# Optimization experiments

Measured on AMD Instinct MI355X. Metric: run time of the kernel, lower is better.

Reference implementation:

```python
"""One inference step of a hybrid causal decoder trunk (parallel head groups, Hymba-style).

Each layer computes
  x += 0.5 * SwiGLU_1(RMSNorm(x))
  x += W_out [ ConvGroup(h) ; PoolGroup(h) ],  h = RMSNorm(x),  z = h W_in + b_in
  x += 0.5 * SwiGLU_2(RMSNorm(x))
and the trunk ends with one final RMSNorm.

The two head groups are:
  ConvGroup (Conformer convolution module): z[:, :C]*sigmoid(z[:, C:2C]) (GLU) -> causal depthwise conv over positions (width 31)
      -> LayerNorm over channels -> swish. Its second pointwise projection is W_out's conv rows.
  PoolGroup (PoolFormer multi-scale): 4 channel groups, trailing mean over 2/4/8/16 positions (cumulative-sum form,
      divided by the number of existing positions) minus the token -> per-group linear map -> per-channel scale.

16 learned meta tokens are prepended to each prompt sequence (positions 0..15) and dropped from y_prompt.

Inputs:
  x_prompt   (BATCH, SEQ, D_MODEL)          prompt tokens, positions 16..SEQ+15
  x_sample   (DEC_BATCH, DEC_SEQ, D_MODEL)  new tokens at positions PAST_LEN..PAST_LEN+DEC_SEQ-1
  state_conv (DEPTH, DEC_BATCH, 30, C_CONV) last 30 GLU outputs (depthwise conv inputs)
  state_pool (DEPTH, DEC_BATCH, 15, C_POOL) last 15 pooling-group inputs
  weights (per-layer ones have a leading DEPTH axis).

Output tuple:
  (y_prompt        (BATCH, SEQ, D_MODEL),
   y_sample        (DEC_BATCH, DEC_SEQ, D_MODEL),
   new_conv_prompt (DEPTH, BATCH, 30, C_CONV),
   new_pool_prompt (DEPTH, BATCH, 15, C_POOL),
   new_conv_sample (DEPTH, DEC_BATCH, 30, C_CONV),
   new_pool_sample (DEPTH, DEC_BATCH, 15, C_POOL))
"""
import jax, jax.numpy as jnp
from jax import lax

D_MODEL = 1024
BATCH = 8
SEQ = 2048
DEPTH = 1
DEC_BATCH = 128
DEC_SEQ = 4
PAST_LEN = 16384

N_META = 16
MIX_WIDTH = D_MODEL
C_CONV = MIX_WIDTH // 2
C_POOL = MIX_WIDTH - C_CONV
CONV_WIDTH = 31
CONV_HIST = CONV_WIDTH - 1
POOL_WINDOWS = (2, 4, 8, 16)
N_POOL_GROUPS = len(POOL_WINDOWS)
POOL_GROUP = C_POOL // N_POOL_GROUPS
POOL_HIST = max(POOL_WINDOWS) - 1
D_IN = 2 * C_CONV + C_POOL
D_FF = ((8 * D_MODEL // 3 + 127) // 128) * 128
EPS = 1e-6


def rmsnorm(x, g):
    xf = x.astype(jnp.float32)
    y = xf * lax.rsqrt(jnp.mean(xf * xf, axis=-1, keepdims=True) + EPS)
    return (y * g.astype(jnp.float32)).astype(x.dtype)


def layernorm(x, g, b):
    xf = x.astype(jnp.float32)
    mu = jnp.mean(xf, axis=-1, keepdims=True)
    xc = xf - mu
    var = jnp.mean(xc * xc, axis=-1, keepdims=True)
    y = xc * lax.rsqrt(var + EPS) * g.astype(jnp.float32) + b.astype(jnp.float32)
    return y.astype(x.dtype)


def swiglu(x, wg, wu, wd):
    return (jax.nn.silu(x @ wg) * (x @ wu)) @ wd


def depthwise_causal_conv(u_ext, w, b):
    out = lax.conv_general_dilated(
        u_ext, w.astype(u_ext.dtype)[:, None, :], window_strides=(1,), padding="VALID",
        dimension_numbers=("NWC", "WIO", "NWC"), feature_group_count=u_ext.shape[-1])
    return out + b.astype(u_ext.dtype)


def multiscale_pool(p_ext, pos0, w_lin, scale):
    bsz, L, _ = p_ext.shape
    T = L - POOL_HIST
    pf = p_ext.astype(jnp.float32)
    cs = jnp.concatenate([jnp.zeros_like(pf[:, :1]), jnp.cumsum(pf, axis=1)], axis=1)
    end = cs[:, POOL_HIST + 1:]
    pos = pos0 + jnp.arange(T)
    means = []
    for g, w in enumerate(POOL_WINDOWS):
        sl = slice(g * POOL_GROUP, (g + 1) * POOL_GROUP)
        start = cs[:, POOL_HIST + 1 - w: POOL_HIST + 1 - w + T, sl]
        cnt = jnp.minimum(pos + 1, w).astype(jnp.float32)[None, :, None]
        means.append((end[..., sl] - start) / cnt)
    d = jnp.concatenate(means, axis=-1) - pf[:, POOL_HIST:]
    d = d.reshape(bsz, T, N_POOL_GROUPS, POOL_GROUP)
    y = jnp.einsum("btgc,gcd->btgd", d, w_lin.astype(jnp.float32)).reshape(bsz, T, C_POOL)
    return (y * scale.astype(jnp.float32)).astype(p_ext.dtype)


def hybrid_layer(x, conv_prev, pool_prev, pos0,
                 g1, w1g, w1u, w1d, gm, w_in, b_in, w_dw, b_dw, ln_g, ln_b,
                 w_pool, pool_scale, w_out, b_out, g2, w2g, w2u, w2d):
    x = x + 0.5 * swiglu(rmsnorm(x, g1), w1g, w1u, w1d)
    h = rmsnorm(x, gm)
    z = h @ w_in + b_in
    u = z[..., :C_CONV] * jax.nn.sigmoid(z[..., C_CONV:2 * C_CONV])
    p_in = z[..., 2 * C_CONV:]
    u_ext = jnp.concatenate([conv_prev.astype(u.dtype), u], axis=1)
    c = depthwise_causal_conv(u_ext, w_dw, b_dw)
    c = jax.nn.silu(layernorm(c, ln_g, ln_b))
    p_ext = jnp.concatenate([pool_prev.astype(p_in.dtype), p_in], axis=1)
    q = multiscale_pool(p_ext, pos0, w_pool, pool_scale)
    x = x + jnp.concatenate([c, q], axis=-1) @ w_out + b_out
    x = x + 0.5 * swiglu(rmsnorm(x, g2), w2g, w2u, w2d)
    return x, u_ext[:, -CONV_HIST:], p_ext[:, -POOL_HIST:]


def setup_inputs(seed: int = 0) -> dict:
    key = jax.random.key(seed)
    ks = jax.random.split(key, 24)
    n = jax.random.normal
    f = jnp.float32

    def gain(k, shape):
        return 1.0 + 0.05 * n(k, shape, f)

    return {
        "x_prompt": n(ks[0], (BATCH, SEQ, D_MODEL), f),
        "x_sample": n(ks[1], (DEC_BATCH, DEC_SEQ, D_MODEL), f),
        "state_conv": 0.5 * n(ks[2], (DEPTH, DEC_BATCH, CONV_HIST, C_CONV), f),
        "state_pool": n(ks[3], (DEPTH, DEC_BATCH, POOL_HIST, C_POOL), f),
        "meta_tokens": n(ks[4], (N_META, D_MODEL), f),
        "norm_ffn1": gain(ks[5], (DEPTH, D_MODEL)),
        "w_ffn1_gate": n(ks[6], (DEPTH, D_MODEL, D_FF), f) * D_MODEL ** -0.5,
        "w_ffn1_up": n(ks[7], (DEPTH, D_MODEL, D_FF), f) * D_MODEL ** -0.5,
        "w_ffn1_down": n(ks[8], (DEPTH, D_FF, D_MODEL), f) * D_FF ** -0.5,
        "norm_mix": gain(ks[9], (DEPTH, D_MODEL)),
        "w_in": n(ks[10], (DEPTH, D_MODEL, D_IN), f) * D_MODEL ** -0.5,
        "b_in": 0.02 * n(ks[11], (DEPTH, D_IN), f),
        "w_dw": n(ks[12], (DEPTH, CONV_WIDTH, C_CONV), f) * CONV_WIDTH ** -0.5,
        "b_dw": 0.02 * n(ks[13], (DEPTH, C_CONV), f),
        "ln_conv_g": gain(ks[14], (DEPTH, C_CONV)),
        "ln_conv_b": 0.02 * n(ks[15], (DEPTH, C_CONV), f),
        "w_pool": n(ks[16], (DEPTH, N_POOL_GROUPS, POOL_GROUP, POOL_GROUP), f) * POOL_GROUP ** -0.5,
        "pool_scale": gain(ks[17], (DEPTH, C_POOL)),
        "w_out": n(ks[18], (DEPTH, MIX_WIDTH, D_MODEL), f) * MIX_WIDTH ** -0.5,
        "b_out": 0.02 * n(ks[19], (DEPTH, D_MODEL), f),
        "norm_ffn2": gain(ks[20], (DEPTH, D_MODEL)),
        "w_ffn2_gate": n(ks[21], (DEPTH, D_MODEL, D_FF), f) * D_MODEL ** -0.5,
        "w_ffn2_up": n(ks[22], (DEPTH, D_MODEL, D_FF), f) * D_MODEL ** -0.5,
        "w_ffn2_down": n(ks[23], (DEPTH, D_FF, D_MODEL), f) * D_FF ** -0.5,
        "norm_final": gain(jax.random.fold_in(key, 99), (D_MODEL,)),
    }


def reference(x_prompt, x_sample, state_conv, state_pool, meta_tokens,
              norm_ffn1, w_ffn1_gate, w_ffn1_up, w_ffn1_down,
              norm_mix, w_in, b_in, w_dw, b_dw, ln_conv_g, ln_conv_b,
              w_pool, pool_scale, w_out, b_out,
              norm_ffn2, w_ffn2_gate, w_ffn2_up, w_ffn2_down, norm_final):
    bsz = x_prompt.shape[0]
    meta = jnp.broadcast_to(meta_tokens.astype(x_prompt.dtype)[None], (bsz, N_META, D_MODEL))
    xp = jnp.concatenate([meta, x_prompt], axis=1)
    xs = x_sample
    conv_p, pool_p, conv_s, pool_s = [], [], [], []
    for l in range(DEPTH):
        params = (norm_ffn1[l], w_ffn1_gate[l], w_ffn1_up[l], w_ffn1_down[l],
                  norm_mix[l], w_in[l], b_in[l], w_dw[l], b_dw[l], ln_conv_g[l], ln_conv_b[l],
                  w_pool[l], pool_scale[l], w_out[l], b_out[l],
                  norm_ffn2[l], w_ffn2_gate[l], w_ffn2_up[l], w_ffn2_down[l])
        zc = jnp.zeros((bsz, CONV_HIST, C_CONV), xp.dtype)
        zp = jnp.zeros((bsz, POOL_HIST, C_POOL), xp.dtype)
        xp, cpn, ppn = hybrid_layer(xp, zc, zp, 0, *params)
        xs, csn, psn = hybrid_layer(xs, state_conv[l], state_pool[l], PAST_LEN, *params)
        conv_p.append(cpn)
        pool_p.append(ppn)
        conv_s.append(csn)
        pool_s.append(psn)
    y_prompt = rmsnorm(xp, norm_final)[:, N_META:]
    y_sample = rmsnorm(xs, norm_final)
    new_conv_prompt = jnp.stack(conv_p, axis=0)
    new_pool_prompt = jnp.stack(pool_p, axis=0)
    new_conv_sample = jnp.stack(conv_s, axis=0)
    new_pool_sample = jnp.stack(pool_s, axis=0)
    return (y_prompt, y_sample, new_conv_prompt, new_pool_prompt, new_conv_sample, new_pool_sample)
```

## Files before the change

### kernel.hip

```cpp
#include <hip/hip_runtime.h>
#include <hip/hip_cooperative_groups.h>
#include <cstdio>
#include <cstdint>
namespace cg = cooperative_groups;

#ifndef MK_N_LAUNCHES
#define MK_N_LAUNCHES 1
#endif

#define LAS __attribute__((address_space(3)))
typedef unsigned short bf16_t;
typedef short bf16x8 __attribute__((ext_vector_type(8)));
typedef float f32x4 __attribute__((ext_vector_type(4)));
typedef unsigned u32x4 __attribute__((ext_vector_type(4)));
typedef unsigned u32x2 __attribute__((ext_vector_type(2)));

constexpr int D = 1024, FF = 2816, NB = 8, NMETA = 16, SEQ = 2048, TP = NMETA + SEQ  , MPR = NB * TP  ;
constexpr int NSB = 128, TS = 4, MSA = NSB * TS  , M = MPR + MSA  , MP = 17152  ;
constexpr int CC = 512, CPL = 512, DIN = 1536, CW = 31, CH = 30, PH = 15, PG = 128;
constexpr float EPS = 1e-6f;
constexpr int PAST_LEN = 16384;

constexpr size_t MiB = 1u << 20;
constexpr size_t WS_CTL = 0, CTL_ZERO_BYTES = 64 * 1024;
// ... 16 lines not shown
struct Unit { int pm, pn; };
struct Gemm { const bf16_t* A; const bf16_t* Bt; int M, N, K; };

struct StaticOrder {
    int nM, nN, nwg, G, c;
    __device__ void init(int M_, int N_, int G_, int c_) { nM = M_ / BM; nN = N_ / BM; nwg = nM * nN; G = G_; c = c_; }
    __device__ bool next(int i, Unit& u) const {
        const long L = (long)i * G + c; if (L >= nwg) return false;
        int wgid = (int)L; { const int q = nwg / NXCD, r = nwg % NXCD, xcd = wgid % NXCD, off = wgid / NXCD; wgid = (xcd < r ? xcd * (q + 1) : r * (q + 1) + (xcd - r) * q) + off; }
        const int nig = WGM * nN, gid = wgid / nig, fm = gid * WGM, gsz = (nM - fm) < WGM ? (nM - fm) : WGM;
        u.pm = fm + ((wgid % nig) % gsz); u.pn = (wgid % nig) / gsz; return true;
    }
    __device__ __forceinline__ void a_ready(const Unit&) const {}
    __device__ __forceinline__ void done(const Unit&) const {}
};

__device__ __forceinline__ unsigned cvt_pk_bf16(float lo, float hi) { unsigned r; asm volatile("v_cvt_pk_bf16_f32 %0, %1, %2" : "=v"(r) : "v"(lo), "v"(hi)); return r; }
__device__ __forceinline__ float sigmoidf_(float x) { return __builtin_amdgcn_rcpf(1.0f + __builtin_amdgcn_exp2f(-1.44269504089f * x)); }

__device__ __forceinline__ float row_rs(const float* ssq, int row, int fq) {
    const f32x4 p = *(const f32x4*)(ssq + (size_t)row * 16 + 4 * fq);
    float s = (p.x + p.y) + (p.z + p.w);
    s += __shfl_xor(s, 16); s += __shfl_xor(s, 32);
    return __builtin_amdgcn_rsqf(s * (1.0f / D) + EPS);
}


template <bool SCALE> struct EpiSwiglu {
    static constexpr bool PERM = true, AFTER_DRAIN = false;
    bf16_t* O; const float* ssq;
    __device__ __forceinline__ void operator()(const f32x4 (&acc)[2][2][4][2], const Unit& u, int wr, int wc, int fr, int fq) const {
        const int row0 = u.pm * BM + wr * 64 + fr, col0 = u.pn * HALF + wc * 32 + 8 * fq;
#pragma unroll
        for (int ai = 0; ai < 2; ++ai)
#pragma unroll
            for (int m = 0; m < 4; ++m) {
                const int row = row0 + ai * HALF + m * 16;
                float r = 1.0f; if (SCALE) r = row_rs(ssq, row, fq);
                unsigned w[4];
#pragma unroll
                for (int n = 0; n < 2; ++n) {
                    f32x4 g = acc[ai][0][m][n], up = acc[ai][1][m][n];
                    if (SCALE) { g = g * r; up = up * r; }
                    float v[4];
#pragma unroll
                    for (int j = 0; j < 4; ++j) v[j] = g[j] * sigmoidf_(g[j]) * up[j];
                    w[2 * n] = cvt_pk_bf16(v[0], v[1]); w[2 * n + 1] = cvt_pk_bf16(v[2], v[3]);
                }
                *(u32x4*)(O + (size_t)row * FF + col0) = (u32x4){w[0], w[1], w[2], w[3]};
            }
    }
};

template <bool BIAS, bool WRITE_XB> struct EpiResid {
    static constexpr bool PERM = false, AFTER_DRAIN = false;
    float* X; bf16_t* XB; float* ssq; const float* bias; float alpha;
    __device__ __forceinline__ void operator()(const f32x4 (&acc)[2][2][4][2], const Unit& u, int wr, int wc, int fr, int fq) const {
        const int row0 = u.pm * BM + wr * 64 + fr, col0 = u.pn * BM + wc * 32 + 4 * fq;
        f32x4 bv[2][2];
#pragma unroll
        for (int bj = 0; bj < 2; ++bj)
#pragma unroll
            for (int n = 0; n < 2; ++n) bv[bj][n] = BIAS ? *(const f32x4*)(bias + col0 + bj * HALF + n * 16) : (f32x4){0.f, 0.f, 0.f, 0.f};
#pragma unroll
        for (int ai = 0; ai < 2; ++ai)
#pragma unroll
            for (int m = 0; m < 4; ++m) {
                const int row = row0 + ai * HALF + m * 16; const size_t off = (size_t)row * D + col0; float s = 0.f;
#pragma unroll
                for (int bj = 0; bj < 2; ++bj)
#pragma unroll
                    for (int n = 0; n < 2; ++n) {
                        f32x4 x = *(const f32x4*)(X + off + bj * HALF + n * 16);
                        x = x + acc[ai][bj][m][n] * alpha + bv[bj][n];
                        *(f32x4*)(X + off + bj * HALF + n * 16) = x;
                        s += (x[0] * x[0] + x[1] * x[1]) + (x[2] * x[2] + x[3] * x[3]);
                        if (WRITE_XB) *(u32x2*)(XB + off + bj * HALF + n * 16) = (u32x2){cvt_pk_bf16(x[0], x[1]), cvt_pk_bf16(x[2], x[3])};
                    }
                s += __shfl_xor(s, 16); s += __shfl_xor(s, 32);
                if (fq == 0) ssq[(size_t)row * 16 + u.pn * 4 + wc] = s;
                asm volatile("" ::: "memory");
            }
    }
};

struct EpiWin {
    static constexpr bool PERM = true, AFTER_DRAIN = false;
    bf16_t* UP; const float* ssq; const float* bin;
    __device__ __forceinline__ void operator()(const f32x4 (&acc)[2][2][4][2], const Unit& u, int wr, int wc, int fr, int fq) const {
        const int row0 = u.pm * BM + wr * 64 + fr, cc0 = wc * 32 + 8 * fq;
        if (u.pn < 4) {
            f32x4 ba[2], bg[2];
#pragma unroll
            for (int n = 0; n < 2; ++n) { ba[n] = *(const f32x4*)(bin + u.pn * HALF + cc0 + 4 * n); bg[n] = *(const f32x4*)(bin + CC + u.pn * HALF + cc0 + 4 * n); }
#pragma unroll
            for (int ai = 0; ai < 2; ++ai)
#pragma unroll
                for (int m = 0; m < 4; ++m) {
                    const int row = row0 + ai * HALF + m * 16; const float r = row_rs(ssq, row, fq);
                    unsigned w[4];
#pragma unroll
                    for (int n = 0; n < 2; ++n) {
                        const f32x4 a = acc[ai][0][m][n] * r + ba[n], g = acc[ai][1][m][n] * r + bg[n];
                        float v[4];
#pragma unroll
                        for (int j = 0; j < 4; ++j) v[j] = a[j] * sigmoidf_(g[j]);
                        w[2 * n] = cvt_pk_bf16(v[0], v[1]); w[2 * n + 1] = cvt_pk_bf16(v[2], v[3]);
                    }
                    *(u32x4*)(UP + (size_t)row * 1024 + u.pn * HALF + cc0) = (u32x4){w[0], w[1], w[2], w[3]};
                }
        } else {
            const int zc0 = 1024 + (u.pn - 4) * BM + cc0, oc0 = CC + (u.pn - 4) * BM + cc0;
            f32x4 bz[2][2];
#pragma unroll
            for (int bj = 0; bj < 2; ++bj)
#pragma unroll
                for (int n = 0; n < 2; ++n) bz[bj][n] = *(const f32x4*)(bin + zc0 + bj * HALF + 4 * n);
#pragma unroll
            for (int ai = 0; ai < 2; ++ai)
#pragma unroll
                for (int m = 0; m < 4; ++m) {
                    const int row = row0 + ai * HALF + m * 16; const float r = row_rs(ssq, row, fq);
#pragma unroll
                    for (int bj = 0; bj < 2; ++bj) {
                        const f32x4 v0 = acc[ai][bj][m][0] * r + bz[bj][0], v1 = acc[ai][bj][m][1] * r + bz[bj][1];
                        *(u32x4*)(UP + (size_t)row * 1024 + oc0 + bj * HALF) = (u32x4){cvt_pk_bf16(v0[0], v0[1]), cvt_pk_bf16(v0[2], v0[3]), cvt_pk_bf16(v1[0], v1[1]), cvt_pk_bf16(v1[2], v1[3])};
// ... 162 lines not shown
    return b;
}
__device__ __forceinline__ void xcd_barrier_complete(unsigned* bar, unsigned x, unsigned& nloc, unsigned& nx) {
    const unsigned G = gridDim.x * gridDim.y * gridDim.z;
    unsigned sum, cnt, mine, sp = 0u;
    for (;;) {
        sum = 0u; cnt = 0u; mine = 0u;
#pragma unroll
        for (unsigned j = 0; j < 16; ++j) { const unsigned c = xb_ld(&bar[XB_XCNT(j)]); sum += c; cnt += (c > 0u) ? 1u : 0u; mine = (j == x) ? c : mine; }
        if (sum == G) break;
        __builtin_amdgcn_s_sleep(1);
        if ((++sp & 255u) == 0u) { if (xb_ld(&bar[XB_TMO])) break; if (sp > XB_SPIN_CAP) { atomicAdd(&bar[XB_TMO], 1u); break; } }
    }
    nloc = mine > 0u ? mine : 1u; nx = cnt > 0u ? cnt : 1u;
}
__device__ __forceinline__ void xcd_barrier(const XcdBarrier& b) {
    asm volatile("s_waitcnt vmcnt(0)" ::: "memory");
    __syncthreads();
    if (threadIdx.x == 0) {
        unsigned* bar = b.bar;
        __builtin_amdgcn_s_waitcnt(0);
        unsigned nloc = b.st[0], nx = b.st[1];
        if (nloc == 0u) { xcd_barrier_complete(bar, b.x, nloc, nx); b.st[0] = nloc; b.st[1] = nx; }
        const unsigned old = xb_add(&bar[XB_XSUB(b.x)], 1u);
        const unsigned gen = old / nloc;
        if (old + 1u == (gen + 1u) * nloc) {
            __builtin_amdgcn_fence(__ATOMIC_RELEASE, "agent");
            asm volatile("s_waitcnt vmcnt(0)" ::: "memory");
            const unsigned og = xb_add(&bar[XB_TOP], 1u);
            const unsigned tg = og / nx;
            if (og + 1u == (tg + 1u) * nx) xb_add(&bar[XB_TOPGEN], 1u);
            else XB_SPIN(xb_ld(&bar[XB_TOPGEN]) == tg, bar);
            __builtin_amdgcn_fence(__ATOMIC_ACQUIRE, "agent");
            xb_add(&bar[XB_XGEN(b.x)], 1u);
            asm volatile("s_waitcnt vmcnt(0)" ::: "memory");
        } else {
            XB_SPIN(xb_ld(&bar[XB_XGEN(b.x)]) == gen, bar);
            __builtin_amdgcn_fence(__ATOMIC_ACQUIRE, "agent");
            asm volatile("s_waitcnt vmcnt(0)" ::: "memory");
        }
    }
    __syncthreads();
}

struct Args {
    const float* in[25];
    float* out; unsigned char* ws;
    int ph_lo, ph_hi, use_cg, pad;
};
enum { I_XP = 0, I_XS, I_SC, I_SP, I_META, I_G1, I_W1G, I_W1U, I_W1D, I_GM, I_WIN, I_BIN, I_WDW, I_BDW, I_LNG, I_LNB, I_WPOOL, I_PSCALE, I_WOUT, I_BOUT, I_G2, I_W2G, I_W2U, I_W2D, I_GF };
constexpr size_t O_YP = 0, O_YS = (size_t)NB * SEQ * D, O_CP = O_YS + (size_t)MSA * D, O_PP = O_CP + (size_t)NB * CH * CC, O_CS = O_PP + (size_t)NB * PH * CPL, O_PS = O_CS + (size_t)NSB * CH * CC, O_END = O_PS + (size_t)NSB * PH * CPL;

__device__ __forceinline__ void transpose_item(const float* W, int K, int N, const float* gain, bf16_t* WT, int dest_row0, int k0, int n0, LAS float* scr, int lane) {
#pragma unroll 8
    for (int i = 0; i < 32; ++i) { const int kk = 2 * i + (lane >> 5); float v = W[(size_t)(k0 + kk) * N + n0 + (lane & 31)]; if (gain) v *= gain[k0 + kk]; scr[kk * 33 + (lane & 31)] = v; }
    asm volatile("s_waitcnt lgkmcnt(0)" ::: "memory");
    const int c = lane & 7;
#pragma unroll
    for (int j = 0; j < 4; ++j) { const int n = (lane >> 3) + 8 * j; const LAS float* s = scr + (8 * c) * 33 + n;
        u32x4 o; o.x = pk2(s[0 * 33], s[1 * 33]); o.y = pk2(s[2 * 33], s[3 * 33]); o.z = pk2(s[4 * 33], s[5 * 33]); o.w = pk2(s[6 * 33], s[7 * 33]);
        *(u32x4*)(WT + (size_t)(dest_row0 + n) * K + k0 + 8 * c) = o; }
    asm volatile("s_waitcnt lgkmcnt(0)" ::: "memory");
}

__device__ __forceinline__ const float* x0_row(const Args& a, int row) {
    if (row < MPR) { const int b = row / TP, t = row - b * TP; return t < NMETA ? a.in[I_META] + (size_t)t * D : a.in[I_XP] + ((size_t)b * SEQ + (t - NMETA)) * D; }
    return a.in[I_XS] + (size_t)(row - MPR) * D;
}

__device__ __forceinline__ void prep_phase(const Args& a, LAS unsigned char* lds, int gw, int NGW, int wave, int lane) {
    unsigned char* ws = a.ws;
    LAS float* scr = (LAS float*)(lds + wave * 16384);
    constexpr int I_FFN_GU = (D / 64) * (FF / 32);
    constexpr int I_FFN_D = (FF / 64) * (D / 32);
    constexpr int I_WIN_ = (D / 64) * (DIN / 32);
    constexpr int I_WOUT_ = (CC / 64) * (D / 32);
    constexpr int NITEMS = 6 * I_FFN_GU + I_WIN_ + I_WOUT_;
    static_assert(I_FFN_GU == I_FFN_D, "items");
    for (int it = gw; it < NITEMS; it += NGW) {
        int r = it;
        if (r < 6 * I_FFN_GU) {
            const int which = r / I_FFN_GU; r -= which * I_FFN_GU;
            const int ffn = which / 3, part = which % 3;
            if (part < 2) {
                const float* W = a.in[(ffn ? I_W2G : I_W1G) + part]; const float* gain = a.in[ffn ? I_G2 : I_G1];
                bf16_t* WT = (bf16_t*)(ws + (ffn ? WS_W2C : WS_W1C));
                const int nblk = FF / 32, kb = r / nblk, nb = r % nblk, n0 = nb * 32;
                const int dest = (n0 / 128) * 256 + part * 128 + (n0 % 128);
                transpose_item(W, D, FF, gain, WT, dest, kb * 64, n0, scr, lane);
            } else {
                const float* W = a.in[ffn ? I_W2D : I_W1D]; bf16_t* WT = (bf16_t*)(ws + (ffn ? WS_W2D : WS_W1D));
                const int nblk = D / 32, kb = r / nblk, nb = r % nblk;
                transpose_item(W, FF, D, nullptr, WT, nb * 32, kb * 64, nb * 32, scr, lane);
            }
            continue;
        }
        r -= 6 * I_FFN_GU;
        if (r < I_WIN_) {
            const int nblk = DIN / 32, kb = r / nblk, nb = r % nblk, n0 = nb * 32;
            int dest;
            if (n0 < CC) dest = (n0 / 128) * 256 + (n0 % 128);
            else if (n0 < 2 * CC) dest = ((n0 - CC) / 128) * 256 + 128 + (n0 % 128);
            else dest = n0;
            transpose_item(a.in[I_WIN], D, DIN, a.in[I_GM], (bf16_t*)(ws + WS_WIN), dest, kb * 64, n0, scr, lane);
            continue;
        }
        r -= I_WIN_;
        { const int nblk = D / 32, kb = r / nblk, nb = r % nblk;
          transpose_item(a.in[I_WOUT], D, D, nullptr, (bf16_t*)(ws + WS_WOUT), nb * 32, kb * 64, nb * 32, scr, lane); }
    }
    {
        const float* wp = a.in[I_WPOOL]; const float* ps = a.in[I_PSCALE]; const float* wo = a.in[I_WOUT]; bf16_t* WT = (bf16_t*)(ws + WS_WOUT);
        for (int it = gw; it < 1024; it += NGW) {
            const int g = it >> 8, cb = (it >> 4) & 15, nb = it & 15, n = nb * 64 + lane;
            float accv[8];
#pragma unroll
            for (int j = 0; j < 8; ++j) accv[j] = 0.f;
            for (int d = 0; d < PG; ++d) {
                const float wv = wo[(size_t)(CC + g * PG + d) * D + n] * ps[g * PG + d];
#pragma unroll
                for (int j = 0; j < 8; ++j) accv[j] += wp[((size_t)g * PG + cb * 8 + j) * PG + d] * wv;
            }
            *(u32x4*)(WT + (size_t)n * D + CC + g * PG + cb * 8) = (u32x4){pk2(accv[0], accv[1]), pk2(accv[2], accv[3]), pk2(accv[4], accv[5]), pk2(accv[6], accv[7])};
        }
    }
    {
        float* X = (float*)(ws + WS_X); bf16_t* XB = (bf16_t*)(ws + WS_XB);
        for (int row = gw; row < MP; row += NGW) {
            f32x4 v[4];
            if (row < M) { const f32x4* xr = (const f32x4*)x0_row(a, row) + lane;
#pragma unroll
                for (int j = 0; j < 4; ++j) v[j] = xr[64 * j]; }
            else {
#pragma unroll
                for (int j = 0; j < 4; ++j) v[j] = (f32x4){0.f, 0.f, 0.f, 0.f}; }
            float s = 0.f;
#pragma unroll
            for (int j = 0; j < 4; ++j) s += (v[j].x * v[j].x + v[j].y * v[j].y) + (v[j].z * v[j].z + v[j].w * v[j].w);
            const float r = __builtin_amdgcn_rsqf(wave_sum(s) * (1.0f / D) + EPS);
            f32x4* xo = (f32x4*)(X + (size_t)row * D) + lane; u32x2* bo = (u32x2*)(XB + (size_t)row * D) + lane;
#pragma unroll
            for (int j = 0; j < 4; ++j) { xo[64 * j] = v[j]; bo[64 * j] = (u32x2){pk2(v[j].x * r, v[j].y * r), pk2(v[j].z * r, v[j].w * r)}; }
        }
    }
}

constexpr int MIX_R = 32;
constexpr int NCH_P = (TP + MIX_R - 1) / MIX_R;
constexpr int N_CHUNKS = NB * NCH_P + NSB;
__device__ __forceinline__ void mixer_phase(const Args& a, LAS unsigned char* lds, int vcu, int G, int tid, int wave, int lane) {
    unsigned char* ws = a.ws;
    const bf16_t* UP = (const bf16_t*)(ws + WS_UP); bf16_t* A4 = (bf16_t*)(ws + WS_A4);
    LAS float* Cb = (LAS float*)lds;
    LAS unsigned short* Db = (LAS unsigned short*)(lds + 65536);
    const int c = tid;
    float w[CW];
#pragma unroll
    for (int k = 0; k < CW; ++k) w[k] = a.in[I_WDW][k * CC + c];
    const float bdw = a.in[I_BDW][c];
    const int pgrp = c >> 7;
    const float* lng = a.in[I_LNG]; const float* lnb = a.in[I_LNB];
    for (int ch = vcu; ch < N_CHUNKS; ch += G) {
        const bool samp = ch >= NB * NCH_P;
        int rowbase, t0, nrows, pos0; const float* hc = nullptr; const float* hp = nullptr;
        if (!samp) { const int b = ch / NCH_P, j = ch - b * NCH_P; t0 = j * MIX_R; nrows = (TP - t0) < MIX_R ? (TP - t0) : MIX_R; rowbase = b * TP; pos0 = t0; }
        else { const int b = ch - NB * NCH_P; t0 = 0; nrows = TS; rowbase = MPR + b * TS; pos0 = PAST_LEN; hc = a.in[I_SC] + (size_t)b * CH * CC; hp = a.in[I_SP] + (size_t)b * PH * CPL; }
        float win[CH + 8], pw[PH + 8];
#pragma unroll
        for (int j = 0; j < CH; ++j) {
            const int t = t0 - CH + j;
            float v = 0.f;
            if (samp) v = hc[j * CC + c];
            else if (t >= 0) v = bf2f(UP[(size_t)(rowbase + t) * 1024 + c]);
            win[j] = v;
        }
#pragma unroll
        for (int j = 0; j < PH; ++j) {
            const int t = t0 - PH + j;
            float v = 0.f;
            if (samp) v = hp[j * CPL + c];
            else if (t >= 0) v = bf2f(UP[(size_t)(rowbase + t) * 1024 + CC + c]);
            pw[j] = v;
        }
        const int ngrp = (nrows + 7) >> 3;
        for (int g = 0; g < ngrp; ++g) {
#pragma unroll
            for (int i = 0; i < 8; ++i) {
                const int t = g * 8 + i; float vu = 0.f, vp = 0.f;
                if (t < nrows) { const bf16_t* rp = UP + (size_t)(rowbase + t0 + t) * 1024; vu = bf2f(rp[c]); vp = bf2f(rp[CC + c]); }
                win[CH + i] = vu; pw[PH + i] = vp;
            }
#pragma unroll
            for (int i = 0; i < 8; ++i) {
                float o = bdw;
#pragma unroll
                for (int k = 0; k < CW; ++k) o += w[k] * win[i + k];
                Cb[(g * 8 + i) * CC + c] = o;
                const float* q = pw + PH + i;
                const float s2 = q[0] + q[-1];
                const float s4 = s2 + (q[-2] + q[-3]);
                const float s8 = s4 + ((q[-4] + q[-5]) + (q[-6] + q[-7]));
                const float s16 = s8 + (((q[-8] + q[-9]) + (q[-10] + q[-11])) + ((q[-12] + q[-13]) + (q[-14] + q[-15])));
                const float ssel = pgrp == 0 ? s2 : (pgrp == 1 ? s4 : (pgrp == 2 ? s8 : s16));
                const int wlen = 2 << pgrp; const int pos = pos0 + g * 8 + i;
                const float cnt = (float)((pos + 1) < wlen ? (pos + 1) : wlen);
                const float dv = ssel / cnt - q[0];
                Db[(g * 8 + i) * CPL + c] = (unsigned short)f2bf(dv);
            }
#pragma unroll
            for (int j = 0; j < CH; ++j) win[j] = win[j + 8];
#pragma unroll
            for (int j = 0; j < PH; ++j) pw[j] = pw[j + 8];
        }
        __syncthreads();
        for (int rr = wave; rr < nrows; rr += NWAVES) {
            const f32x4 v0 = *(const LAS f32x4*)(Cb + rr * CC + 8 * lane), v1 = *(const LAS f32x4*)(Cb + rr * CC + 8 * lane + 4);
            const float mean = wave_sum((v0.x + v0.y) + (v0.z + v0.w) + (v1.x + v1.y) + (v1.z + v1.w)) * (1.0f / CC);
            const f32x4 d0 = v0 - mean, d1 = v1 - mean;
            const float var = wave_sum((d0.x * d0.x + d0.y * d0.y) + (d0.z * d0.z + d0.w * d0.w) + (d1.x * d1.x + d1.y * d1.y) + (d1.z * d1.z + d1.w * d1.w)) * (1.0f / CC);
            const float rstd = __builtin_amdgcn_rsqf(var + EPS);
            const f32x4 g0 = *(const f32x4*)(lng + 8 * lane), g1 = *(const f32x4*)(lng + 8 * lane + 4), b0 = *(const f32x4*)(lnb + 8 * lane), b1 = *(const f32x4*)(lnb + 8 * lane + 4);
            f32x4 y0 = d0 * rstd * g0 + b0, y1 = d1 * rstd * g1 + b1;
#pragma unroll
            for (int j = 0; j < 4; ++j) { y0[j] = y0[j] * pg8::sigmoidf_(y0[j]); y1[j] = y1[j] * pg8::sigmoidf_(y1[j]); }
            bf16_t* orow = A4 + (size_t)(rowbase + t0 + rr) * 1024;
            *(u32x4*)(orow + 8 * lane) = (u32x4){pk2(y0.x, y0.y), pk2(y0.z, y0.w), pk2(y1.x, y1.y), pk2(y1.z, y1.w)};
            *(u32x4*)(orow + CC + 8 * lane) = *(const LAS u32x4*)(Db + rr * CPL + 8 * lane);
        }
        __syncthreads();
    }
    for (int i = vcu * NTHREADS + tid; i < (MP - M) * 1024 / 8; i += G * NTHREADS) *(u32x4*)(A4 + (size_t)M * 1024 + (size_t)i * 8) = (u32x4){0u, 0u, 0u, 0u};
    {
        float* out = a.out;
        const int gt = vcu * NTHREADS + tid, GT = G * NTHREADS;
        for (int i = gt; i < NB * CH * CC; i += GT) { const int cch = i % CC, j = (i / CC) % CH, b = i / (CC * CH); out[O_CP + i] = bf2f(UP[(size_t)(b * TP + TP - CH + j) * 1024 + cch]); }
        for (int i = gt; i < NB * PH * CPL; i += GT) { const int cch = i % CPL, j = (i / CPL) % PH, b = i / (CPL * PH); out[O_PP + i] = bf2f(UP[(size_t)(b * TP + TP - PH + j) * 1024 + CC + cch]); }
        for (int i = gt; i < NSB * CH * CC; i += GT) { const int cch = i % CC, j = (i / CC) % CH, b = i / (CC * CH);
            out[O_CS + i] = (j < CH - TS) ? a.in[I_SC][((size_t)b * CH + j + TS) * CC + cch] : bf2f(UP[(size_t)(MPR + b * TS + (j - (CH - TS))) * 1024 + cch]); }
        for (int i = gt; i < NSB * PH * CPL; i += GT) { const int cch = i % CPL, j = (i / CPL) % PH, b = i / (CPL * PH);
            out[O_PS + i] = (j < PH - TS) ? a.in[I_SP][((size_t)b * PH + j + TS) * CPL + cch] : bf2f(UP[(size_t)(MPR + b * TS + (j - (PH - TS))) * 1024 + CC + cch]); }
    }
}

__device__ __forceinline__ void final_phase(const Args& a, int gw, int NGW, int lane) {
    const float* X = (const float*)(a.ws + WS_X); const float* ssq = (const float*)(a.ws + WS_SSQ3); const float* gf = a.in[I_GF];
    f32x4 gv[4];
#pragma unroll
    for (int j = 0; j < 4; ++j) gv[j] = *((const f32x4*)gf + lane + 64 * j);
    constexpr int NOUT = NB * SEQ + MSA;
    for (int o = gw; o < NOUT; o += NGW) {
        int row; float* dst;
        if (o < NB * SEQ) { const int b = o / SEQ, t = o - b * SEQ; row = b * TP + NMETA + t; dst = a.out + O_YP + (size_t)o * D; }
        else { row = MPR + (o - NB * SEQ); dst = a.out + O_YS + (size_t)(o - NB * SEQ) * D; }
        const f32x4* sp = (const f32x4*)(ssq + (size_t)row * 16);
        const f32x4 p0 = sp[0], p1 = sp[1], p2 = sp[2], p3 = sp[3];
        const float s = (((p0.x + p0.y) + (p0.z + p0.w)) + ((p1.x + p1.y) + (p1.z + p1.w))) + (((p2.x + p2.y) + (p2.z + p2.w)) + ((p3.x + p3.y) + (p3.z + p3.w)));
        const float r = __builtin_amdgcn_rsqf(s * (1.0f / D) + EPS);
        const f32x4* xr = (const f32x4*)(X + (size_t)row * D) + lane; f32x4* yo = (f32x4*)dst + lane;
#pragma unroll
        for (int j = 0; j < 4; ++j) yo[64 * j] = xr[64 * j] * r * gv[j];
    }
}

__global__ void __launch_bounds__(NTHREADS, 2) mk_fwd(Args args) {
    extern __shared__ __attribute__((aligned(16))) unsigned char lds_raw[];
    LAS unsigned char* lds = (LAS unsigned char*)lds_raw;
    volatile LAS unsigned* MISC = (volatile LAS unsigned*)(lds + LDSCTL_OFF);
    const int tid = threadIdx.x, lane = tid & 63, wave = __builtin_amdgcn_readfirstlane(tid >> 6);
    const int G = gridDim.x; const int bx = blockIdx.x; const int vcu = (G % 8 == 0) ? (bx % 8) * (G / 8) + bx / 8 : bx;
    const int gw = vcu * NWAVES + wave, NGW = G * NWAVES;
    unsigned char* ws = args.ws;
    if (tid < 64) MISC[tid] = 0u;
    __syncthreads();
    XcdBarrier bar; bar.bar = (unsigned*)(ws + WS_CTL) + 1024; bar.x = 0; bar.st = nullptr;
    if (MK_N_LAUNCHES == 1) bar = xcd_barrier_post((unsigned*)(ws + WS_CTL) + 1024, MISC + 8);
    const int lo = args.ph_lo, hi = args.ph_hi;
#define IN(k) (lo <= (k) && (k) < hi)
#define BOTH(k) (IN(k) && IN((k) + 1))
#define GRID_BAR() do { if (args.use_cg) { cg::this_grid().sync(); } else { xcd_barrier(bar); } } while (0)

    bf16_t* XB = (bf16_t*)(ws + WS_XB); float* X = (float*)(ws + WS_X); bf16_t* R1 = (bf16_t*)(ws + WS_R1);
    float* SSQ1 = (float*)(ws + WS_SSQ1); float* SSQ2 = (float*)(ws + WS_SSQ2); float* SSQ3 = (float*)(ws + WS_SSQ3);

    if (IN(0)) { prep_phase(args, lds, gw, NGW, wave, lane); if (BOTH(0)) { cg::this_grid().sync(); } }

    if (IN(1)) {
        pg8::Gemm g{XB, (const bf16_t*)(ws + WS_W1C), MP, 2 * FF, D}; pg8::StaticOrder S; S.init(MP, 2 * FF, G, bx);
        pg8::EpiSwiglu<false> E{R1, nullptr};
        pg8::gemm_phase<pg8::EpiSwiglu<false>, pg8::StaticOrder, PG8_ALIGN, PG8_SP2>(lds, g, S, E);
        if (BOTH(1)) GRID_BAR();
    }
    if (IN(2)) {
        pg8::Gemm g{R1, (const bf16_t*)(ws + WS_W1D), MP, D, FF}; pg8::StaticOrder S; S.init(MP, D, G, bx);
        pg8::EpiResid<false, true> E{X, XB, SSQ1, nullptr, 0.5f};
        pg8::gemm_phase<pg8::EpiResid<false, true>, pg8::StaticOrder, PG8_ALIGN, PG8_SP2>(lds, g, S, E);
        if (BOTH(2)) GRID_BAR();
    }
    if (IN(3)) {
        pg8::Gemm g{XB, (const bf16_t*)(ws + WS_WIN), MP, DIN, D}; pg8::StaticOrder S; S.init(MP, DIN, G, bx);
        pg8::EpiWin E{(bf16_t*)(ws + WS_UP), SSQ1, args.in[I_BIN]};
        pg8::gemm_phase<pg8::EpiWin, pg8::StaticOrder, PG8_ALIGN, PG8_SP2>(lds, g, S, E);
        if (BOTH(3)) GRID_BAR();
    }
    if (IN(4)) { mixer_phase(args, lds, vcu, G, tid, wave, lane); if (BOTH(4)) GRID_BAR(); }
    if (IN(5)) {
        pg8::Gemm g{(const bf16_t*)(ws + WS_A4), (const bf16_t*)(ws + WS_WOUT), MP, D, D}; pg8::StaticOrder S; S.init(MP, D, G, bx);
        pg8::EpiResid<true, true> E{X, XB, SSQ2, args.in[I_BOUT], 1.0f};
        pg8::gemm_phase<pg8::EpiResid<true, true>, pg8::StaticOrder, PG8_ALIGN, PG8_SP2>(lds, g, S, E);
        if (BOTH(5)) GRID_BAR();
    }
    if (IN(6)) {
        pg8::Gemm g{XB, (const bf16_t*)(ws + WS_W2C), MP, 2 * FF, D}; pg8::StaticOrder S; S.init(MP, 2 * FF, G, bx);
        pg8::EpiSwiglu<true> E{R1, SSQ2};
        pg8::gemm_phase<pg8::EpiSwiglu<true>, pg8::StaticOrder, PG8_ALIGN, PG8_SP2>(lds, g, S, E);
        if (BOTH(6)) GRID_BAR();
    }
    if (IN(7)) {
        pg8::Gemm g{R1, (const bf16_t*)(ws + WS_W2D), MP, D, FF}; pg8::StaticOrder S; S.init(MP, D, G, bx);
        pg8::EpiResid<false, false> E{X, nullptr, SSQ3, nullptr, 0.5f};
        pg8::gemm_phase<pg8::EpiResid<false, false>, pg8::StaticOrder, PG8_ALIGN, PG8_SP2>(lds, g, S, E);
        if (BOTH(7)) GRID_BAR();
    }
    if (IN(8)) final_phase(args, gw, NGW, lane);
#undef IN
#undef BOTH
#undef GRID_BAR
}

extern "C" void kernel_launch(void* const* d_in, const int* in_sizes, int n_in, void* d_out, int out_size, void* d_ws, size_t ws_size, hipStream_t stream) {
    static int grid = 0;
    if (grid == 0) {
        if (n_in != 25 || (size_t)out_size != O_END || ws_size < WS_END) { fprintf(stderr, "kernel_launch: unexpected shapes (n_in %d out %d ws %zu)\n", n_in, out_size, ws_size); grid = -1; return; }
        int dev = 0, cus = 0, per_cu = 0;
        if (hipGetDevice(&dev) != hipSuccess || hipDeviceGetAttribute(&cus, hipDeviceAttributeMultiprocessorCount, dev) != hipSuccess) { grid = -1; return; }
        if (hipFuncSetAttribute((const void*)mk_fwd, hipFuncAttributeMaxDynamicSharedMemorySize, LDS_BYTES) != hipSuccess) { fprintf(stderr, "kernel_launch: hipFuncSetAttribute failed\n"); grid = -1; return; }
        if (hipOccupancyMaxActiveBlocksPerMultiprocessor(&per_cu, (const void*)mk_fwd, NTHREADS, LDS_BYTES) != hipSuccess || per_cu < 1) { fprintf(stderr, "kernel_launch: occupancy query says %d\n", per_cu); per_cu = 1; }
        (void)hipGetLastError();
        grid = cus * 1;
    }
    if (grid < 0) return;
    (void)hipMemsetAsync((char*)d_ws + WS_CTL, 0, CTL_ZERO_BYTES, stream);
    Args a{};
    for (int i = 0; i < 25; ++i) a.in[i] = (const float*)d_in[i];
    a.out = (float*)d_out; a.ws = (unsigned char*)d_ws;
    if (MK_N_LAUNCHES == 1) {
        a.ph_lo = 0; a.ph_hi = N_PHASES; a.use_cg = 0;
        void* kargs[] = {&a};
        hipError_t e = hipLaunchCooperativeKernel((const void*)mk_fwd, dim3(grid), dim3(NTHREADS), kargs, LDS_BYTES, stream);
        if (e != hipSuccess) fprintf(stderr, "kernel_launch: cooperative launch failed: %s (grid %d)\n", hipGetErrorString(e), grid);
    } else {
        for (int p = 0; p < N_PHASES; ++p) {
            a.ph_lo = p; a.ph_hi = p + 1; a.use_cg = 0;
            hipLaunchKernelGGL(mk_fwd, dim3(grid), dim3(NTHREADS), LDS_BYTES, stream, a);
        }
    }
}
```

Before: 1.102 ms.

## Read raw inputs in first residual epilogue, restructure mixer phase and prep loops

The first FFN residual epilogue now reads the original input rows (meta, prompt, sample) directly, so the prep phase no longer writes the fp32 X copy and only emits the normalized bf16 rows, two rows per wave. The mixer phase is rewritten: conv and pool channels are split across waves with two channels per lane, prompt chunks are resized to 32 per sequence, next rows are prefetched, pool results are written straight to global memory, and LayerNorm runs on double-buffered 16-row blocks to cut barriers. The weight transpose and pool-weight folding loops batch their global loads ahead of use. Debug duplicate-phase probes are added behind a macro that is off by default.

```diff
diff --git a/kernel.hip b/kernel.hip
--- a/kernel.hip
+++ b/kernel.hip
@@ -92,9 +92,9 @@
     }
 };
 
-template <bool BIAS, bool WRITE_XB> struct EpiResid {
+template <bool BIAS, bool WRITE_XB, bool SRC0 = false> struct EpiResid {
     static constexpr bool PERM = false, AFTER_DRAIN = false;
-    float* X; bf16_t* XB; float* ssq; const float* bias; float alpha;
+    float* X; bf16_t* XB; float* ssq; const float* bias; float alpha; const float* xp; const float* xs; const float* meta;
     __device__ __forceinline__ void operator()(const f32x4 (&acc)[2][2][4][2], const Unit& u, int wr, int wc, int fr, int fq) const {
         const int row0 = u.pm * BM + wr * 64 + fr, col0 = u.pn * BM + wc * 32 + 4 * fq;
         f32x4 bv[2][2];
@@ -107,11 +107,15 @@
 #pragma unroll
             for (int m = 0; m < 4; ++m) {
                 const int row = row0 + ai * HALF + m * 16; const size_t off = (size_t)row * D + col0; float s = 0.f;
+                const float* srow = X + off;
+                if (SRC0) { if (row < MPR) { const int b = row / TP, t = row - b * TP; srow = (t < NMETA ? meta + (size_t)t * D : xp + ((size_t)b * SEQ + (t - NMETA)) * D) + col0; }
+                            else srow = xs + (size_t)((row < M ? row : M - 1) - MPR) * D + col0; }
 #pragma unroll
                 for (int bj = 0; bj < 2; ++bj)
 #pragma unroll
                     for (int n = 0; n < 2; ++n) {
-                        f32x4 x = *(const f32x4*)(X + off + bj * HALF + n * 16);
+                        f32x4 x = *(const f32x4*)(srow + bj * HALF + n * 16);
+                        if (SRC0 && row >= M) x = (f32x4){0.f, 0.f, 0.f, 0.f};
                         x = x + acc[ai][bj][m][n] * alpha + bv[bj][n];
                         *(f32x4*)(X + off + bj * HALF + n * 16) = x;
                         s += (x[0] * x[0] + x[1] * x[1]) + (x[2] * x[2] + x[3] * x[3]);
@@ -380,8 +384,11 @@
 constexpr size_t O_YP = 0, O_YS = (size_t)NB * SEQ * D, O_CP = O_YS + (size_t)MSA * D, O_PP = O_CP + (size_t)NB * CH * CC, O_CS = O_PP + (size_t)NB * PH * CPL, O_PS = O_CS + (size_t)NSB * CH * CC, O_END = O_PS + (size_t)NSB * PH * CPL;
 
 __device__ __forceinline__ void transpose_item(const float* W, int K, int N, const float* gain, bf16_t* WT, int dest_row0, int k0, int n0, LAS float* scr, int lane) {
-#pragma unroll 8
-    for (int i = 0; i < 32; ++i) { const int kk = 2 * i + (lane >> 5); float v = W[(size_t)(k0 + kk) * N + n0 + (lane & 31)]; if (gain) v *= gain[k0 + kk]; scr[kk * 33 + (lane & 31)] = v; }
+    float tv[32];
+#pragma unroll
+    for (int i = 0; i < 32; ++i) { const int kk = 2 * i + (lane >> 5); tv[i] = W[(size_t)(k0 + kk) * N + n0 + (lane & 31)]; }
+#pragma unroll
+    for (int i = 0; i < 32; ++i) { const int kk = 2 * i + (lane >> 5); float v = tv[i]; if (gain) v *= gain[k0 + kk]; scr[kk * 33 + (lane & 31)] = v; }
     asm volatile("s_waitcnt lgkmcnt(0)" ::: "memory");
     const int c = lane & 7;
 #pragma unroll
@@ -444,119 +451,151 @@
             float accv[8];
 #pragma unroll
             for (int j = 0; j < 8; ++j) accv[j] = 0.f;
-            for (int d = 0; d < PG; ++d) {
-                const float wv = wo[(size_t)(CC + g * PG + d) * D + n] * ps[g * PG + d];
-#pragma unroll
-                for (int j = 0; j < 8; ++j) accv[j] += wp[((size_t)g * PG + cb * 8 + j) * PG + d] * wv;
+            for (int d0 = 0; d0 < PG; d0 += 16) {
+                float wv[16];
+#pragma unroll
+                for (int dd = 0; dd < 16; ++dd) wv[dd] = wo[(size_t)(CC + g * PG + d0 + dd) * D + n];
+#pragma unroll
+                for (int dd = 0; dd < 16; ++dd) { const float x = wv[dd] * ps[g * PG + d0 + dd];
+#pragma unroll
+                    for (int j = 0; j < 8; ++j) accv[j] += wp[((size_t)g * PG + cb * 8 + j) * PG + d0 + dd] * x; }
             }
             *(u32x4*)(WT + (size_t)n * D + CC + g * PG + cb * 8) = (u32x4){pk2(accv[0], accv[1]), pk2(accv[2], accv[3]), pk2(accv[4], accv[5]), pk2(accv[6], accv[7])};
         }
     }
     {
-        float* X = (float*)(ws + WS_X); bf16_t* XB = (bf16_t*)(ws + WS_XB);
-        for (int row = gw; row < MP; row += NGW) {
-            f32x4 v[4];
-            if (row < M) { const f32x4* xr = (const f32x4*)x0_row(a, row) + lane;
-#pragma unroll
-                for (int j = 0; j < 4; ++j) v[j] = xr[64 * j]; }
-            else {
-#pragma unroll
-                for (int j = 0; j < 4; ++j) v[j] = (f32x4){0.f, 0.f, 0.f, 0.f}; }
-            float s = 0.f;
-#pragma unroll
-            for (int j = 0; j < 4; ++j) s += (v[j].x * v[j].x + v[j].y * v[j].y) + (v[j].z * v[j].z + v[j].w * v[j].w);
-            const float r = __builtin_amdgcn_rsqf(wave_sum(s) * (1.0f / D) + EPS);
-            f32x4* xo = (f32x4*)(X + (size_t)row * D) + lane; u32x2* bo = (u32x2*)(XB + (size_t)row * D) + lane;
-#pragma unroll
-            for (int j = 0; j < 4; ++j) { xo[64 * j] = v[j]; bo[64 * j] = (u32x2){pk2(v[j].x * r, v[j].y * r), pk2(v[j].z * r, v[j].w * r)}; }
-        }
-    }
-}
-
-constexpr int MIX_R = 32;
-constexpr int NCH_P = (TP + MIX_R - 1) / MIX_R;
-constexpr int N_CHUNKS = NB * NCH_P + NSB;
+        bf16_t* XB = (bf16_t*)(ws + WS_XB);
+        for (int rp = gw; rp < MP / 2; rp += NGW) {
+            f32x4 v[2][4];
+#pragma unroll
+            for (int h = 0; h < 2; ++h) {
+                const int row = 2 * rp + h;
+                if (row < M) { const f32x4* xr = (const f32x4*)x0_row(a, row) + lane;
+#pragma unroll
+                    for (int j = 0; j < 4; ++j) v[h][j] = xr[64 * j]; }
+                else {
+#pragma unroll
+                    for (int j = 0; j < 4; ++j) v[h][j] = (f32x4){0.f, 0.f, 0.f, 0.f}; }
+            }
+#pragma unroll
+            for (int h = 0; h < 2; ++h) {
+                float s = 0.f;
+#pragma unroll
+                for (int j = 0; j < 4; ++j) s += (v[h][j].x * v[h][j].x + v[h][j].y * v[h][j].y) + (v[h][j].z * v[h][j].z + v[h][j].w * v[h][j].w);
+                const float r = __builtin_amdgcn_rsqf(wave_sum(s) * (1.0f / D) + EPS);
+                u32x2* bo = (u32x2*)(XB + (size_t)(2 * rp + h) * D) + lane;
+#pragma unroll
+                for (int j = 0; j < 4; ++j) bo[64 * j] = (u32x2){pk2(v[h][j].x * r, v[h][j].y * r), pk2(v[h][j].z * r, v[h][j].w * r)};
+            }
+        }
+    }
+}
+
+typedef float f32x2 __attribute__((ext_vector_type(2)));
+constexpr int N_PCH = 32;
+constexpr int N_CHUNKS = NB * N_PCH + NSB;
+__device__ __forceinline__ f32x2 unpk_bf2(unsigned u) { f32x2 r; r.x = __builtin_bit_cast(float, u << 16); r.y = __builtin_bit_cast(float, u & 0xffff0000u); return r; }
 __device__ __forceinline__ void mixer_phase(const Args& a, LAS unsigned char* lds, int vcu, int G, int tid, int wave, int lane) {
     unsigned char* ws = a.ws;
-    const bf16_t* UP = (const bf16_t*)(ws + WS_UP); bf16_t* A4 = (bf16_t*)(ws + WS_A4);
+    const bf16_t* UP = (const bf16_t*)(a.ws + WS_UP); bf16_t* A4 = (bf16_t*)(a.ws + WS_A4);
     LAS float* Cb = (LAS float*)lds;
-    LAS unsigned short* Db = (LAS unsigned short*)(lds + 65536);
-    const int c = tid;
-    float w[CW];
-#pragma unroll
-    for (int k = 0; k < CW; ++k) w[k] = a.in[I_WDW][k * CC + c];
-    const float bdw = a.in[I_BDW][c];
-    const int pgrp = c >> 7;
+    const bool convw = wave < 4;
+    const int c2 = 2 * ((wave & 3) * 64 + lane);
+    const int pgrp = wave & 3;
+    f32x2 w[CW]; f32x2 bdw = (f32x2){0.f, 0.f};
+    if (convw) {
+#pragma unroll
+        for (int k = 0; k < CW; ++k) w[k] = *(const f32x2*)(a.in[I_WDW] + k * CC + c2);
+        bdw = *(const f32x2*)(a.in[I_BDW] + c2);
+    } else {
+#pragma unroll
+        for (int k = 0; k < CW; ++k) w[k] = (f32x2){0.f, 0.f};
+    }
     const float* lng = a.in[I_LNG]; const float* lnb = a.in[I_LNB];
+    const int colofs = convw ? c2 : CC + c2;
+    int buf = 0;
     for (int ch = vcu; ch < N_CHUNKS; ch += G) {
-        const bool samp = ch >= NB * NCH_P;
-        int rowbase, t0, nrows, pos0; const float* hc = nullptr; const float* hp = nullptr;
-        if (!samp) { const int b = ch / NCH_P, j = ch - b * NCH_P; t0 = j * MIX_R; nrows = (TP - t0) < MIX_R ? (TP - t0) : MIX_R; rowbase = b * TP; pos0 = t0; }
-        else { const int b = ch - NB * NCH_P; t0 = 0; nrows = TS; rowbase = MPR + b * TS; pos0 = PAST_LEN; hc = a.in[I_SC] + (size_t)b * CH * CC; hp = a.in[I_SP] + (size_t)b * PH * CPL; }
-        float win[CH + 8], pw[PH + 8];
+        const bool samp = ch >= NB * N_PCH;
+        int rowbase, t0, nrows, pos0; const float* hist = nullptr;
+        if (!samp) { const int b = ch >> 5, j = ch & 31; t0 = (j * TP) >> 5; nrows = (((j + 1) * TP) >> 5) - t0; rowbase = b * TP; pos0 = t0; }
+        else { const int b = ch - NB * N_PCH; t0 = 0; nrows = TS; rowbase = MPR + b * TS; pos0 = PAST_LEN;
+               hist = convw ? a.in[I_SC] + (size_t)b * CH * CC + c2 : a.in[I_SP] + (size_t)b * PH * CPL + c2; }
+        const bf16_t* src = UP + (size_t)(rowbase + t0) * 1024 + colofs;
+        f32x2 win[CH + 8];
+        const int nh = convw ? CH : PH;
 #pragma unroll
         for (int j = 0; j < CH; ++j) {
-            const int t = t0 - CH + j;
-            float v = 0.f;
-            if (samp) v = hc[j * CC + c];
-            else if (t >= 0) v = bf2f(UP[(size_t)(rowbase + t) * 1024 + c]);
+            f32x2 v = (f32x2){0.f, 0.f};
+            const int hj = j - (CH - nh);
+            if (hj >= 0) {
+                if (samp) v = *(const f32x2*)(hist + hj * CC);
+                else { const int t = t0 - nh + hj; if (t >= 0) v = unpk_bf2(*(const unsigned*)(src + (ptrdiff_t)(hj - nh) * 1024)); }
+            }
             win[j] = v;
         }
-#pragma unroll
-        for (int j = 0; j < PH; ++j) {
-            const int t = t0 - PH + j;
-            float v = 0.f;
-            if (samp) v = hp[j * CPL + c];
-            else if (t >= 0) v = bf2f(UP[(size_t)(rowbase + t) * 1024 + CC + c]);
-            pw[j] = v;
-        }
+        unsigned nx[8];
+#pragma unroll
+        for (int i = 0; i < 8; ++i) nx[i] = (i < nrows) ? *(const unsigned*)(src + (size_t)i * 1024) : 0u;
         const int ngrp = (nrows + 7) >> 3;
         for (int g = 0; g < ngrp; ++g) {
 #pragma unroll
-            for (int i = 0; i < 8; ++i) {
-                const int t = g * 8 + i; float vu = 0.f, vp = 0.f;
-                if (t < nrows) { const bf16_t* rp = UP + (size_t)(rowbase + t0 + t) * 1024; vu = bf2f(rp[c]); vp = bf2f(rp[CC + c]); }
-                win[CH + i] = vu; pw[PH + i] = vp;
-            }
-#pragma unroll
-            for (int i = 0; i < 8; ++i) {
-                float o = bdw;
-#pragma unroll
-                for (int k = 0; k < CW; ++k) o += w[k] * win[i + k];
-                Cb[(g * 8 + i) * CC + c] = o;
-                const float* q = pw + PH + i;
-                const float s2 = q[0] + q[-1];
-                const float s4 = s2 + (q[-2] + q[-3]);
-                const float s8 = s4 + ((q[-4] + q[-5]) + (q[-6] + q[-7]));
-                const float s16 = s8 + (((q[-8] + q[-9]) + (q[-10] + q[-11])) + ((q[-12] + q[-13]) + (q[-14] + q[-15])));
-                const float ssel = pgrp == 0 ? s2 : (pgrp == 1 ? s4 : (pgrp == 2 ? s8 : s16));
-                const int wlen = 2 << pgrp; const int pos = pos0 + g * 8 + i;
-                const float cnt = (float)((pos + 1) < wlen ? (pos + 1) : wlen);
-                const float dv = ssel / cnt - q[0];
-                Db[(g * 8 + i) * CPL + c] = (unsigned short)f2bf(dv);
+            for (int i = 0; i < 8; ++i) win[CH + i] = unpk_bf2(nx[i]);
+            if (g + 1 < ngrp) {
+#pragma unroll
+                for (int i = 0; i < 8; ++i) { const int t = (g + 1) * 8 + i; nx[i] = (t < nrows) ? *(const unsigned*)(src + (size_t)t * 1024) : 0u; }
+            }
+            if (convw) {
+                LAS float* cb = Cb + buf * (16 * CC) + ((g & 1) * 8) * CC + c2;
+#pragma unroll
+                for (int i = 0; i < 8; ++i) {
+                    f32x2 o = bdw;
+#pragma unroll
+                    for (int k = 0; k < CW; ++k) o = w[k] * win[i + k] + o;
+                    *(LAS f32x2*)(cb + i * CC) = o;
+                }
+            } else {
+                const float wl = (float)(2 << pgrp);
+#pragma unroll
+                for (int i = 0; i < 8; ++i) {
+                    const int q = CH + i;
+                    const f32x2 s2 = win[q] + win[q - 1];
+                    const f32x2 s4 = s2 + (win[q - 2] + win[q - 3]);
+                    const f32x2 s8 = s4 + ((win[q - 4] + win[q - 5]) + (win[q - 6] + win[q - 7]));
+                    const f32x2 s16 = s8 + (((win[q - 8] + win[q - 9]) + (win[q - 10] + win[q - 11])) + ((win[q - 12] + win[q - 13]) + (win[q - 14] + win[q - 15])));
+                    const f32x2 ssel = pgrp == 0 ? s2 : (pgrp == 1 ? s4 : (pgrp == 2 ? s8 : s16));
+                    const int t = g * 8 + i; const float posp1 = (float)(pos0 + t + 1);
+                    const float inv = 1.0f / (posp1 < wl ? posp1 : wl);
+                    const f32x2 dv = ssel * inv - win[q];
+                    if (t < nrows) *(unsigned*)(A4 + (size_t)(rowbase + t0 + t) * 1024 + colofs) = pk2(dv.x, dv.y);
+                }
             }
 #pragma unroll
             for (int j = 0; j < CH; ++j) win[j] = win[j + 8];
-#pragma unroll
-            for (int j = 0; j < PH; ++j) pw[j] = pw[j + 8];
-        }
-        __syncthreads();
-        for (int rr = wave; rr < nrows; rr += NWAVES) {
-            const f32x4 v0 = *(const LAS f32x4*)(Cb + rr * CC + 8 * lane), v1 = *(const LAS f32x4*)(Cb + rr * CC + 8 * lane + 4);
-            const float mean = wave_sum((v0.x + v0.y) + (v0.z + v0.w) + (v1.x + v1.y) + (v1.z + v1.w)) * (1.0f / CC);
-            const f32x4 d0 = v0 - mean, d1 = v1 - mean;
-            const float var = wave_sum((d0.x * d0.x + d0.y * d0.y) + (d0.z * d0.z + d0.w * d0.w) + (d1.x * d1.x + d1.y * d1.y) + (d1.z * d1.z + d1.w * d1.w)) * (1.0f / CC);
-            const float rstd = __builtin_amdgcn_rsqf(var + EPS);
-            const f32x4 g0 = *(const f32x4*)(lng + 8 * lane), g1 = *(const f32x4*)(lng + 8 * lane + 4), b0 = *(const f32x4*)(lnb + 8 * lane), b1 = *(const f32x4*)(lnb + 8 * lane + 4);
-            f32x4 y0 = d0 * rstd * g0 + b0, y1 = d1 * rstd * g1 + b1;
-#pragma unroll
-            for (int j = 0; j < 4; ++j) { y0[j] = y0[j] * pg8::sigmoidf_(y0[j]); y1[j] = y1[j] * pg8::sigmoidf_(y1[j]); }
-            bf16_t* orow = A4 + (size_t)(rowbase + t0 + rr) * 1024;
-            *(u32x4*)(orow + 8 * lane) = (u32x4){pk2(y0.x, y0.y), pk2(y0.z, y0.w), pk2(y1.x, y1.y), pk2(y1.z, y1.w)};
-            *(u32x4*)(orow + CC + 8 * lane) = *(const LAS u32x4*)(Db + rr * CPL + 8 * lane);
-        }
-        __syncthreads();
-    }
+            if ((g & 1) || g + 1 == ngrp) {
+                __syncthreads();
+                const int blk0 = (g >> 1) * 16;
+#pragma unroll
+                for (int h = 0; h < 2; ++h) {
+                    const int lr = wave + 8 * h, t = blk0 + lr;
+                    if (t < nrows) {
+                        const LAS float* cr = Cb + buf * (16 * CC) + lr * CC + 8 * lane;
+                        const f32x4 v0 = *(const LAS f32x4*)cr, v1 = *(const LAS f32x4*)(cr + 4);
+                        const float mean = wave_sum(((v0.x + v0.y) + (v0.z + v0.w)) + ((v1.x + v1.y) + (v1.z + v1.w))) * (1.0f / CC);
+                        const f32x4 d0 = v0 - mean, d1 = v1 - mean;
+                        const float var = wave_sum(((d0.x * d0.x + d0.y * d0.y) + (d0.z * d0.z + d0.w * d0.w)) + ((d1.x * d1.x + d1.y * d1.y) + (d1.z * d1.z + d1.w * d1.w))) * (1.0f / CC);
+                        const float rstd = __builtin_amdgcn_rsqf(var + EPS);
+                        const f32x4 g0 = *(const f32x4*)(lng + 8 * lane), g1 = *(const f32x4*)(lng + 8 * lane + 4), b0 = *(const f32x4*)(lnb + 8 * lane), b1 = *(const f32x4*)(lnb + 8 * lane + 4);
+                        f32x4 y0 = d0 * rstd * g0 + b0, y1 = d1 * rstd * g1 + b1;
+#pragma unroll
+                        for (int j = 0; j < 4; ++j) { y0[j] = y0[j] * pg8::sigmoidf_(y0[j]); y1[j] = y1[j] * pg8::sigmoidf_(y1[j]); }
+                        *(u32x4*)(A4 + (size_t)(rowbase + t0 + t) * 1024 + 8 * lane) = (u32x4){pk2(y0.x, y0.y), pk2(y0.z, y0.w), pk2(y1.x, y1.y), pk2(y1.z, y1.w)};
+                    }
+                }
+                buf ^= 1;
+            }
+        }
+    }
+    __syncthreads();
     for (int i = vcu * NTHREADS + tid; i < (MP - M) * 1024 / 8; i += G * NTHREADS) *(u32x4*)(A4 + (size_t)M * 1024 + (size_t)i * 8) = (u32x4){0u, 0u, 0u, 0u};
     {
         float* out = a.out;
@@ -569,6 +608,7 @@
             out[O_PS + i] = (j < PH - TS) ? a.in[I_SP][((size_t)b * PH + j + TS) * CPL + cch] : bf2f(UP[(size_t)(MPR + b * TS + (j - (PH - TS))) * 1024 + CC + cch]); }
     }
 }
+
 
 __device__ __forceinline__ void final_phase(const Args& a, int gw, int NGW, int lane) {
     const float* X = (const float*)(a.ws + WS_X); const float* ssq = (const float*)(a.ws + WS_SSQ3); const float* gf = a.in[I_GF];
@@ -610,7 +650,10 @@
     bf16_t* XB = (bf16_t*)(ws + WS_XB); float* X = (float*)(ws + WS_X); bf16_t* R1 = (bf16_t*)(ws + WS_R1);
     float* SSQ1 = (float*)(ws + WS_SSQ1); float* SSQ2 = (float*)(ws + WS_SSQ2); float* SSQ3 = (float*)(ws + WS_SSQ3);
 
-    if (IN(0)) { prep_phase(args, lds, gw, NGW, wave, lane); if (BOTH(0)) { cg::this_grid().sync(); } }
+#ifndef PROBE_DUP
+#define PROBE_DUP -1
+#endif
+    if (IN(0)) { prep_phase(args, lds, gw, NGW, wave, lane); if (PROBE_DUP == 0) { __syncthreads(); prep_phase(args, lds, gw, NGW, wave, lane); } if (BOTH(0)) { cg::this_grid().sync(); } }
 
     if (IN(1)) {
         pg8::Gemm g{XB, (const bf16_t*)(ws + WS_W1C), MP, 2 * FF, D}; pg8::StaticOrder S; S.init(MP, 2 * FF, G, bx);
@@ -620,8 +663,8 @@
     }
     if (IN(2)) {
         pg8::Gemm g{R1, (const bf16_t*)(ws + WS_W1D), MP, D, FF}; pg8::StaticOrder S; S.init(MP, D, G, bx);
-        pg8::EpiResid<false, true> E{X, XB, SSQ1, nullptr, 0.5f};
-        pg8::gemm_phase<pg8::EpiResid<false, true>, pg8::StaticOrder, PG8_ALIGN, PG8_SP2>(lds, g, S, E);
+        pg8::EpiResid<false, true, true> E{X, XB, SSQ1, nullptr, 0.5f, args.in[I_XP], args.in[I_XS], args.in[I_META]};
+        pg8::gemm_phase<pg8::EpiResid<false, true, true>, pg8::StaticOrder, PG8_ALIGN, PG8_SP2>(lds, g, S, E);
         if (BOTH(2)) GRID_BAR();
     }
     if (IN(3)) {
@@ -630,10 +673,10 @@
         pg8::gemm_phase<pg8::EpiWin, pg8::StaticOrder, PG8_ALIGN, PG8_SP2>(lds, g, S, E);
         if (BOTH(3)) GRID_BAR();
     }
-    if (IN(4)) { mixer_phase(args, lds, vcu, G, tid, wave, lane); if (BOTH(4)) GRID_BAR(); }
+    if (IN(4)) { mixer_phase(args, lds, vcu, G, tid, wave, lane); if (PROBE_DUP == 4) { __syncthreads(); mixer_phase(args, lds, vcu, G, tid, wave, lane); } if (BOTH(4)) GRID_BAR(); }
     if (IN(5)) {
         pg8::Gemm g{(const bf16_t*)(ws + WS_A4), (const bf16_t*)(ws + WS_WOUT), MP, D, D}; pg8::StaticOrder S; S.init(MP, D, G, bx);
-        pg8::EpiResid<true, true> E{X, XB, SSQ2, args.in[I_BOUT], 1.0f};
+        pg8::EpiResid<true, true> E{X, XB, SSQ2, args.in[I_BOUT], 1.0f, nullptr, nullptr, nullptr};
         pg8::gemm_phase<pg8::EpiResid<true, true>, pg8::StaticOrder, PG8_ALIGN, PG8_SP2>(lds, g, S, E);
         if (BOTH(5)) GRID_BAR();
     }
@@ -645,11 +688,11 @@
     }
     if (IN(7)) {
         pg8::Gemm g{R1, (const bf16_t*)(ws + WS_W2D), MP, D, FF}; pg8::StaticOrder S; S.init(MP, D, G, bx);
-        pg8::EpiResid<false, false> E{X, nullptr, SSQ3, nullptr, 0.5f};
+        pg8::EpiResid<false, false> E{X, nullptr, SSQ3, nullptr, 0.5f, nullptr, nullptr, nullptr};
         pg8::gemm_phase<pg8::EpiResid<false, false>, pg8::StaticOrder, PG8_ALIGN, PG8_SP2>(lds, g, S, E);
         if (BOTH(7)) GRID_BAR();
     }
-    if (IN(8)) final_phase(args, gw, NGW, lane);
+    if (IN(8)) { final_phase(args, gw, NGW, lane); if (PROBE_DUP == 8) final_phase(args, gw, NGW, lane); }
 #undef IN
 #undef BOTH
 #undef GRID_BAR
```

Result: faster. 981.9 us (-10.9%).
